# Performance work log

Measured on AMD Instinct MI355X. Metric: run time of the kernel, lower is better.

The kernel has to match this reference:

```python
"""Hybrid decoder trunk with parallel head groups (Hymba-style integration).

Each of DEPTH layers:
  h = RMSNorm(x)
  p = h @ W_in  (one combined input projection; columns split among all head groups)
    short-conv group (4 heads x 64):    y_A = B * causal_dwconv3(C * h_A)
    chunked spatial-gating group (4x64): y_B = u * (tril(W_s) v_chunk + b), chunks of 128
    stick-breaking attention (8 x 64):  y_C = sum_{s<t} beta_ts prod_{s<j<t}(1-beta_tj) v_s
  per-group RMSNorm, concat over head groups -> @ W_out, residual add
  h2 = RMSNorm(x); gated MLP with causal depthwise width-3 conv between up-projection
  and activation; residual add
Final RMSNorm.

Inputs:  x (BATCH, SEQ, D_MODEL) float32 plus per-layer stacked parameters.
Output:  (BATCH, SEQ, D_MODEL).
"""
import math
import jax, jax.numpy as jnp
from jax import lax
import numpy as np

D_MODEL = 1024
BATCH = 1
SEQ = 16384
DEPTH = 4

HEAD_DIM = 64
CONV_HEADS = 4
CONV_WIDTH = CONV_HEADS * HEAD_DIM
SGU_HEADS = 4
SGU_WIDTH = SGU_HEADS * HEAD_DIM
SB_HEADS = 8
SB_WIDTH = SB_HEADS * HEAD_DIM
D_MIX = CONV_WIDTH + SGU_WIDTH + SB_WIDTH
CHUNK = 128
SB_BLOCK = 128
CONV_K = 3
D_FF = 2816
EPS = 1e-6
IN_SIZES = (CONV_WIDTH, CONV_WIDTH, CONV_WIDTH,
            SGU_WIDTH, SGU_WIDTH,
            SB_WIDTH, SB_WIDTH, SB_WIDTH)
IN_COLS = sum(IN_SIZES)
IN_SPLITS = tuple(int(s) for s in np.cumsum(IN_SIZES)[:-1])
OUT_SPLITS = (CONV_WIDTH, CONV_WIDTH + SGU_WIDTH)


def rmsnorm(x, g):
    xf = x.astype(jnp.float32)
    y = xf * lax.rsqrt(jnp.mean(xf * xf, axis=-1, keepdims=True) + EPS)
    return (y * g.astype(jnp.float32)).astype(x.dtype)


def causal_dwconv(x, w):
    S = x.shape[1]
    xp = jnp.pad(x, ((0, 0), (CONV_K - 1, 0), (0, 0)))
    y = w[0] * xp[:, 0:S]
    for i in range(1, CONV_K):
        y = y + w[i] * xp[:, i:i + S]
    return y


def spatial_gating(u, v, g_norm, w_s, b_s):
    Bsz, S, _ = v.shape
    v = rmsnorm(v, g_norm)
    vc = v.reshape(Bsz, S // CHUNK, CHUNK, SGU_HEADS, HEAD_DIM)
    mask = jnp.tril(jnp.ones((CHUNK, CHUNK), dtype=w_s.dtype))
    mixed = jnp.einsum('hts,bcshd->bcthd', w_s * mask, vc)
    mixed = mixed + b_s.T[None, None, :, :, None]
    return u * mixed.reshape(Bsz, S, SGU_WIDTH)


def stick_breaking_attention(q, k, v):
    Bsz, S, H, Dh = q.shape
    f32 = jnp.float32
    q = (q.astype(f32) * (1.0 / math.sqrt(Dh))).transpose(0, 2, 1, 3)
    k = k.astype(f32).transpose(0, 2, 1, 3)
    v = v.astype(f32).transpose(0, 2, 1, 3)
    n_blocks = S // SB_BLOCK
    t_idx = jnp.arange(SB_BLOCK)[:, None]
    s_idx = jnp.arange(SB_BLOCK)[None, :]

    def query_block(i):
        q_blk = lax.dynamic_slice_in_dim(q, i * SB_BLOCK, SB_BLOCK, axis=2)

        def key_step(n, carry):
            acc, log_surv = carry
            j = i - n
            k_blk = lax.dynamic_slice_in_dim(k, j * SB_BLOCK, SB_BLOCK, axis=2)
            v_blk = lax.dynamic_slice_in_dim(v, j * SB_BLOCK, SB_BLOCK, axis=2)
            z = jnp.einsum('bhtd,bhsd->bhts', q_blk, k_blk)
            valid = (j < i) | (s_idx < t_idx)
            log_1mb = jnp.where(valid, jax.nn.log_sigmoid(-z), 0.0)
            suffix = lax.cumsum(log_1mb, axis=3, reverse=True) - log_1mb
            log_w = jax.nn.log_sigmoid(z) + suffix + log_surv[..., None]
            w = jnp.where(valid, jnp.exp(log_w), 0.0)
            acc = acc + jnp.einsum('bhts,bhsd->bhtd', w, v_blk)
            return acc, log_surv + jnp.sum(log_1mb, axis=-1)

        init = (jnp.zeros((Bsz, H, SB_BLOCK, Dh), f32),
                jnp.zeros((Bsz, H, SB_BLOCK), f32))
        acc, _ = lax.fori_loop(0, i + 1, key_step, init)
        return acc

    out = lax.map(query_block, jnp.arange(n_blocks))
    return out.transpose(1, 0, 3, 2, 4).reshape(Bsz, S, H * Dh)


def setup_inputs(seed: int = 0) -> dict:
    key = jax.random.key(seed)
    ks = jax.random.split(key, 16)
    n = jax.random.normal
    f32 = jnp.float32
    return {
        "x": n(ks[0], (BATCH, SEQ, D_MODEL), f32),
        "norm_mix": 1.0 + 0.05 * n(ks[1], (DEPTH, D_MODEL), f32),
        "w_in": n(ks[2], (DEPTH, D_MODEL, IN_COLS), f32) * D_MODEL ** -0.5,
        "conv_w": n(ks[3], (DEPTH, CONV_K, CONV_WIDTH), f32) * CONV_K ** -0.5,
        "sgu_norm": 1.0 + 0.05 * n(ks[4], (DEPTH, SGU_WIDTH), f32),
        "sgu_w": n(ks[5], (DEPTH, SGU_HEADS, CHUNK, CHUNK), f32) * CHUNK ** -0.5,
        "sgu_b": 1.0 + 0.1 * n(ks[6], (DEPTH, SGU_HEADS, CHUNK), f32),
        "out_norm": 1.0 + 0.05 * n(ks[7], (DEPTH, D_MIX), f32),
        "w_out": n(ks[8], (DEPTH, D_MIX, D_MODEL), f32) * D_MIX ** -0.5,
        "norm_ffn": 1.0 + 0.05 * n(ks[9], (DEPTH, D_MODEL), f32),
        "w_up": n(ks[10], (DEPTH, D_MODEL, 2 * D_FF), f32) * D_MODEL ** -0.5,
        "ffn_conv": n(ks[11], (DEPTH, CONV_K, 2 * D_FF), f32) * CONV_K ** -0.5,
        "w_down": n(ks[12], (DEPTH, D_FF, D_MODEL), f32) * D_FF ** -0.5,
        "norm_final": 1.0 + 0.05 * n(ks[13], (D_MODEL,), f32),
    }


def reference(x, norm_mix, w_in, conv_w, sgu_norm, sgu_w, sgu_b, out_norm, w_out,
              norm_ffn, w_up, ffn_conv, w_down, norm_final):
    Bsz, S, _ = x.shape
    for l in range(DEPTH):
        h = rmsnorm(x, norm_mix[l])
        p = h @ w_in[l]
        gb, gc, hc, u, vs, q, k, v = jnp.split(p, IN_SPLITS, axis=-1)
        y_conv = gb * causal_dwconv(gc * hc, conv_w[l])
        y_sgu = spatial_gating(u, vs, sgu_norm[l], sgu_w[l], sgu_b[l])
        y_sb = stick_breaking_attention(
            q.reshape(Bsz, S, SB_HEADS, HEAD_DIM),
            k.reshape(Bsz, S, SB_HEADS, HEAD_DIM),
            v.reshape(Bsz, S, SB_HEADS, HEAD_DIM)).astype(x.dtype)
        g_a, g_b, g_c = jnp.split(out_norm[l], OUT_SPLITS)
        y = jnp.concatenate([rmsnorm(y_conv, g_a), rmsnorm(y_sgu, g_b),
                             rmsnorm(y_sb, g_c)], axis=-1)
        x = x + y @ w_out[l]
        h2 = rmsnorm(x, norm_ffn[l])
        gu = causal_dwconv(h2 @ w_up[l], ffn_conv[l])
        g, up = jnp.split(gu, 2, axis=-1)
        x = x + (jax.nn.silu(g) * up) @ w_down[l]
    return rmsnorm(x, norm_final)
```

## Files before the change

### kernel.hip

```cpp
#include <hip/hip_runtime.h>
#include <hip/hip_cooperative_groups.h>
#include <cstdio>
#include <cstdint>
namespace cg = cooperative_groups;
namespace pg8 {
#define PG8_LAS __attribute__((address_space(3)))
typedef unsigned short bf16_t;
typedef short bf16x8 __attribute__((ext_vector_type(8)));
typedef float f32x4 __attribute__((ext_vector_type(4)));
typedef unsigned u32x4 __attribute__((ext_vector_type(4)));
typedef unsigned u32x2 __attribute__((ext_vector_type(2)));
constexpr int BM = 256, BK = 64, HALF = 128, HTB = HALF * BK * 2  , STAGE_BYTES = 8 * HTB, NXCD = 8, WGM = 8;

__host__ __device__ __forceinline__ int lds_byte(int r, int c) { const int st = (r >> 4) * 2 + (c >> 5), rr = r & 15, cc = c & 31, ob = rr * 64 + cc * 2; return st * 1024 + (ob ^ (((ob >> 9) & 1) << 5)); }
__host__ __device__ __forceinline__ void stage_rc(int b, int& R, int& C) { const int st = b / 1024, sb = b % 1024, swz = sb ^ (((sb >> 9) & 1) << 5); R = (st >> 1) * 16 + swz / 64; C = (st & 1) * 32 + (swz % 64) / 2; }
__host__ __device__ __forceinline__ int perm32(int rho) { const int n = rho >> 4, i = rho & 15; return 8 * (i >> 2) + 4 * n + (i & 3); }

struct Unit { int pm, pn; };
struct Gemm { const bf16_t* A; const bf16_t* Bt; int M, N, K; int arows; };

struct StaticOrder {
    int nM, nN, nwg, G, c;
    __host__ __device__ void init(int M, int N, int G_, int c_) { nM = M / BM; nN = N / BM; nwg = nM * nN; G = G_; c = c_; }
    __host__ __device__ bool next(int i, Unit& u) const {
        const long L = (long)i * G + c; if (L >= nwg) return false;
        int wgid = (int)L; { const int q = nwg / NXCD, r = nwg % NXCD, xcd = wgid % NXCD, off = wgid / NXCD; wgid = (xcd < r ? xcd * (q + 1) : r * (q + 1) + (xcd - r) * q) + off; }
        const int nig = WGM * nN, gid = wgid / nig, fm = gid * WGM, gsz = (nM - fm) < WGM ? (nM - fm) : WGM;
        u.pm = fm + ((wgid % nig) % gsz); u.pn = (wgid % nig) / gsz; return true;
    }
    __device__ __forceinline__ void a_ready(const Unit&) const {}
    __device__ __forceinline__ void done(const Unit&) const {}
};

__device__ __forceinline__ unsigned cvt_pk_bf16(float lo, float hi) { unsigned r; asm volatile("v_cvt_pk_bf16_f32 %0, %1, %2" : "=v"(r) : "v"(lo), "v"(hi)); return r; }
struct EpiScaleBf16 {
    static constexpr bool PERM = true, AFTER_DRAIN = false;
    bf16_t* O; int ldc; const float* part; PG8_LAS float* rsl;
    __device__ __forceinline__ void operator()(const f32x4 (&acc)[2][2][4][2], const Unit& u, int wr, int wc, int fr, int fq) const {
        { const int t = (wr * 4 + wc) * 64 + fq * 16 + fr;
          if (t < 256) { const __attribute__((address_space(1))) f32x4* pp = (const __attribute__((address_space(1))) f32x4*)(part + (size_t)(u.pm * BM + t) * 16); const f32x4 a = pp[0], b = pp[1], c = pp[2], d = pp[3];
              const f32x4 s4 = (a + b) + (c + d); const float ss = (s4[0] + s4[1]) + (s4[2] + s4[3]); rsl[t] = __builtin_amdgcn_rsqf(ss * (1.0f / 1024.0f) + 1e-6f); } }
        asm volatile("s_waitcnt lgkmcnt(0)" ::: "memory"); __builtin_amdgcn_s_barrier(); asm volatile("" ::: "memory");
        const int row0 = u.pm * BM + wr * 64 + fr; const int col0 = u.pn * BM + wc * 32 + 8 * fq;
#pragma unroll
        for (int ai = 0; ai < 2; ++ai)
#pragma unroll
            for (int m = 0; m < 4; ++m) { const int row = row0 + ai * HALF + m * 16;
                const float rs = rsl[ai * HALF + wr * 64 + m * 16 + fr];
                bf16_t* rowp = O + (size_t)row * ldc + col0;
#pragma unroll
                for (int bj = 0; bj < 2; ++bj) { const f32x4 v0 = acc[ai][bj][m][0] * rs, v1 = acc[ai][bj][m][1] * rs;
                    u32x4 w; w.x = cvt_pk_bf16(v0[0], v0[1]); w.y = cvt_pk_bf16(v0[2], v0[3]); w.z = cvt_pk_bf16(v1[0], v1[1]); w.w = cvt_pk_bf16(v1[2], v1[3]);
                    *(__attribute__((address_space(1))) u32x4*)(rowp + bj * HALF) = w; } }
    }
};
struct EpiResid {
    static constexpr bool PERM = true, AFTER_DRAIN = false;
    bf16_t* xb; float* part;
    __device__ __forceinline__ void operator()(const f32x4 (&acc)[2][2][4][2], const Unit& u, int wr, int wc, int fr, int fq) const {
        const int row0 = u.pm * BM + wr * 64 + fr; const int col0 = u.pn * BM + wc * 32 + 8 * fq;
        u32x4 pre[3][2];
#define PG8_RLOAD(g_) do { const size_t o_ = (size_t)(row0 + ((g_) >> 2) * HALF + ((g_) & 3) * 16) * 1024 + col0; \
            pre[(g_) % 3][0] = *(const __attribute__((address_space(1))) u32x4*)(xb + o_); pre[(g_) % 3][1] = *(const __attribute__((address_space(1))) u32x4*)(xb + o_ + HALF); } while (0)
        PG8_RLOAD(0); PG8_RLOAD(1);
#pragma unroll
        for (int g = 0; g < 8; ++g) { const int ai = g >> 2, m = g & 3;
            if (g + 2 < 8) PG8_RLOAD(g + 2);
            asm volatile("" ::: "memory");
            const int row = row0 + ai * HALF + m * 16; const size_t off = (size_t)row * 1024 + col0; float ss = 0.f;
#pragma unroll
            for (int bj = 0; bj < 2; ++bj) { const u32x4 b = pre[g % 3][bj];
                const f32x4 b0 = {__uint_as_float(b.x << 16), __uint_as_float(b.x & 0xffff0000u), __uint_as_float(b.y << 16), __uint_as_float(b.y & 0xffff0000u)};
                const f32x4 b1 = {__uint_as_float(b.z << 16), __uint_as_float(b.z & 0xffff0000u), __uint_as_float(b.w << 16), __uint_as_float(b.w & 0xffff0000u)};
                const f32x4 v0 = acc[ai][bj][m][0] + b0, v1 = acc[ai][bj][m][1] + b1;
                ss += (v0[0] * v0[0] + v0[1] * v0[1]) + (v0[2] * v0[2] + v0[3] * v0[3]) + (v1[0] * v1[0] + v1[1] * v1[1]) + (v1[2] * v1[2] + v1[3] * v1[3]);
                u32x4 w; w.x = cvt_pk_bf16(v0[0], v0[1]); w.y = cvt_pk_bf16(v0[2], v0[3]); w.z = cvt_pk_bf16(v1[0], v1[1]); w.w = cvt_pk_bf16(v1[2], v1[3]);
                *(__attribute__((address_space(1))) u32x4*)(xb + off + bj * HALF) = w; }
            ss += __shfl_xor(ss, 16); ss += __shfl_xor(ss, 32);
            if (fq == 0) ((__attribute__((address_space(1))) float*)part)[(size_t)row * 16 + u.pn * 4 + wc] = ss;
            asm volatile("" ::: "memory"); }
#undef PG8_RLOAD
    }
};
#define PG8_DPP(oldv, srcv, ctrl) __builtin_bit_cast(float, __builtin_amdgcn_update_dpp(__builtin_bit_cast(int, (float)(oldv)), __builtin_bit_cast(int, (float)(srcv)), (ctrl), 0xf, 0xf, false))
#define PG8_ROR(srcv, ctrl) __builtin_bit_cast(float, __builtin_amdgcn_mov_dpp(__builtin_bit_cast(int, (float)(srcv)), (ctrl), 0xf, 0xf, true))
struct EpiGate {
    static constexpr bool PERM = true, AFTER_DRAIN = false;
    bf16_t* Aout; const float* part; const float* fconv; PG8_LAS float* xch;
    __device__ __forceinline__ void operator()(f32x4 (&acc)[2][2][4][2], const Unit& u, int wr, int wc, int fr, int fq) const {
        PG8_LAS float* rsl = xch + 2048;
        { const int t = (wr * 4 + wc) * 64 + fq * 16 + fr;
          if (t < 256) { const int row = u.pm * 254 - 2 + t; const bool ok = row >= 0 && row < 16384; const int rc = ok ? row : 0;
              const __attribute__((address_space(1))) f32x4* pp = (const __attribute__((address_space(1))) f32x4*)(part + (size_t)rc * 16); const f32x4 a = pp[0], b = pp[1], c = pp[2], d = pp[3];
              const f32x4 s4 = (a + b) + (c + d); const float ss = (s4[0] + s4[1]) + (s4[2] + s4[3]);
              rsl[t] = ok ? __builtin_amdgcn_rsqf(ss * (1.0f / 1024.0f) + 1e-6f) : 0.f; } }
        asm volatile("s_waitcnt lgkmcnt(0)" ::: "memory"); __builtin_amdgcn_s_barrier(); asm volatile("" ::: "memory");
        const int ccol = wc * 32 + 8 * fq;
#pragma unroll
        for (int ai = 0; ai < 2; ++ai)
#pragma unroll
            for (int m = 0; m < 4; ++m) { const float rs = rsl[ai * HALF + wr * 64 + m * 16 + fr];
#pragma unroll
                for (int bj = 0; bj < 2; ++bj) { acc[ai][bj][m][0] *= rs; acc[ai][bj][m][1] *= rs; } }
        if (fr >= 14) {
#pragma unroll
            for (int ai = 0; ai < 2; ++ai)
#pragma unroll
                for (int bj = 0; bj < 2; ++bj)
#pragma unroll
                    for (int n = 0; n < 2; ++n) *(PG8_LAS f32x4*)(xch + ((2 * ai + wr) * 2 + (fr & 1)) * 256 + bj * HALF + ccol + 4 * n) = acc[ai][bj][3][n];
        }
        asm volatile("s_waitcnt lgkmcnt(0)" ::: "memory"); __builtin_amdgcn_s_barrier(); asm volatile("" ::: "memory");
        const int ch0 = u.pn * HALF + ccol;
#pragma unroll
        for (int ai = 0; ai < 2; ++ai) {
            const int grp = 2 * ai + wr;
#pragma unroll
            for (int n = 0; n < 2; ++n) {
                asm volatile("" ::: "memory");
                const float* fw = fconv + ch0 + 4 * n;
                const f32x4 wg0 = *(const __attribute__((address_space(1))) f32x4*)(fw), wg1 = *(const __attribute__((address_space(1))) f32x4*)(fw + 5632), wg2 = *(const __attribute__((address_space(1))) f32x4*)(fw + 2 * 5632);
                const f32x4 wu0 = *(const __attribute__((address_space(1))) f32x4*)(fw + 2816), wu1 = *(const __attribute__((address_space(1))) f32x4*)(fw + 5632 + 2816), wu2 = *(const __attribute__((address_space(1))) f32x4*)(fw + 2 * 5632 + 2816);
                f32x4 xpg = {0.f, 0.f, 0.f, 0.f}, xpu = {0.f, 0.f, 0.f, 0.f};
                if (grp > 0) { xpg = *(const PG8_LAS f32x4*)(xch + ((grp - 1) * 2 + (fr & 1)) * 256 + ccol + 4 * n); xpu = *(const PG8_LAS f32x4*)(xch + ((grp - 1) * 2 + (fr & 1)) * 256 + HALF + ccol + 4 * n); }
#pragma unroll
                for (int m = 0; m < 4; ++m) {
                    float o[4];
#pragma unroll
                    for (int j = 0; j < 4; ++j) {
                        const float xg = acc[ai][0][m][n][j], xu = acc[ai][1][m][n][j];
                        const float pg = m > 0 ? acc[ai][0][m > 0 ? m - 1 : 0][n][j] : xpg[j], pu = m > 0 ? acc[ai][1][m > 0 ? m - 1 : 0][n][j] : xpu[j];
                        const float g1 = PG8_DPP(PG8_ROR(pg, 0x121), xg, 0x111), g2 = PG8_DPP(PG8_ROR(pg, 0x122), xg, 0x112);
                        const float u1 = PG8_DPP(PG8_ROR(pu, 0x121), xu, 0x111), u2 = PG8_DPP(PG8_ROR(pu, 0x122), xu, 0x112);
                        const float Gv = wg0[j] * g2 + wg1[j] * g1 + wg2[j] * xg, Uv = wu0[j] * u2 + wu1[j] * u1 + wu2[j] * xu;
                        o[j] = Gv * __builtin_amdgcn_rcpf(1.0f + __expf(-Gv)) * Uv; }
                    const int r = ai * HALF + wr * 64 + m * 16 + fr, row = u.pm * 254 - 2 + r;
                    u32x2 w; w.x = cvt_pk_bf16(o[0], o[1]); w.y = cvt_pk_bf16(o[2], o[3]);
                    if (r >= 2 && row < 16384) *(__attribute__((address_space(1))) u32x2*)(Aout + (size_t)row * 2816 + ch0 + 4 * n) = w; }
            }
        }
    }
};
template <class Epi, class Sched, bool ALIGN_EPI = false, bool SP2 = false>
__device__ __forceinline__ void gemm_phase(PG8_LAS unsigned char* lds, const Gemm g, const Sched& S, const Epi& E) {
    int tid = threadIdx.x; asm volatile("" : "+v"(tid));
    const int wid = __builtin_amdgcn_readfirstlane(tid >> 6), lane = tid & 63, wr = wid >> 2, wc = wid & 3, fr = lane & 15, fq = lane >> 4;
    const int K = g.K, nt = K / BK;
    unsigned voffA[2], voffB[2];
#pragma unroll
    for (int i = 0; i < 2; ++i) { int R, C; stage_rc(tid * 16 + i * 8192, R, C); const int Rb = Epi::PERM ? ((R & ~31) + perm32(R & 31)) : R;
        voffA[i] = (unsigned)(R * K + C) * 2u; voffB[i] = (unsigned)(Rb * K + C) * 2u; }
    const size_t kstep = (size_t)(BK * 2);
    const size_t hstep = (size_t)HALF * K * 2;
    const size_t tstep = 2 * hstep;
    const size_t tstepA = (size_t)g.arows * K * 2;
    const unsigned ldsw = (unsigned)wid * 1024u;
    const int aoff = lds_byte(wr * 64 + fr, fq * 8), boff = lds_byte(wc * 32 + fr, fq * 8);
#define PG8_SA(b, h) (((b) * 2 + (h)) * HTB)
#define PG8_SB(b, h) ((4 + (b) * 2 + (h)) * HTB)
#define PG8_STAGE(bufoff, gbase, voff) do { _Pragma("unroll") for (int _i = 0; _i < 2; ++_i) \
        __builtin_amdgcn_global_load_lds((const unsigned*)((const char*)(gbase) + (voff)[_i]), (PG8_LAS unsigned*)(lds + (bufoff) + ldsw + _i * 8192), 16, 0, 0); } while (0)
#define PG8_LDA(dst, b, h) do { _Pragma("unroll") for (int m = 0; m < 4; ++m) _Pragma("unroll") for (int k = 0; k < 2; ++k) dst[m][k] = *(const PG8_LAS bf16x8*)(lds + PG8_SA(b, h) + aoff + m * 2048 + k * 1024); } while (0)
#define PG8_LDB(dst, b, h) do { _Pragma("unroll") for (int n = 0; n < 2; ++n) _Pragma("unroll") for (int k = 0; k < 2; ++k) dst[n][k] = *(const PG8_LAS bf16x8*)(lds + PG8_SB(b, h) + boff + n * 2048 + k * 1024); } while (0)
#define PG8_MMA(ai, bj, At, Bt) do { __builtin_amdgcn_s_setprio(1); _Pragma("unroll") for (int m = 0; m < 4; ++m) _Pragma("unroll") for (int n = 0; n < 2; ++n) _Pragma("unroll") for (int k = 0; k < 2; ++k) \
        acc[ai][bj][m][n] = __builtin_amdgcn_mfma_f32_16x16x32_bf16(Bt[n][k], At[m][k], acc[ai][bj][m][n], 0, 0, 0); __builtin_amdgcn_s_setprio(0); } while (0)
#define PG8_WAIT_V(n) asm volatile("s_waitcnt vmcnt(" #n ")" ::: "memory")
#define PG8_WAIT_L(n) asm volatile("s_waitcnt lgkmcnt(" #n ")" ::: "memory")
#define PG8_BAR __builtin_amdgcn_s_barrier()
#define PG8_SCHED __builtin_amdgcn_sched_barrier(0)
    Unit cur, nxt; int ui = 0;
    if (!S.next(0, cur)) return;
    f32x4 acc[2][2][4][2];
#pragma unroll
    for (int a = 0; a < 2; ++a)
#pragma unroll
        for (int b = 0; b < 2; ++b)
#pragma unroll
            for (int m = 0; m < 4; ++m)
#pragma unroll
                for (int n = 0; n < 2; ++n) acc[a][b][m][n] = (f32x4){0.f, 0.f, 0.f, 0.f};
    bf16x8 At[4][2], B0[2][2], B1[2][2];
    const char* cA = (const char*)g.A + (size_t)cur.pm * tstepA; const char* cB = (const char*)g.Bt + (size_t)cur.pn * tstep;
    S.a_ready(cur);
    if constexpr (SP2) {
        PG8_STAGE(PG8_SB(0, 0), cB, voffB); PG8_STAGE(PG8_SB(0, 1), cB + hstep, voffB); PG8_STAGE(PG8_SA(0, 0), cA, voffA); PG8_STAGE(PG8_SA(0, 1), cA + hstep, voffA);
        if (wr == 1) PG8_BAR;
        PG8_WAIT_V(2); PG8_BAR;
        PG8_STAGE(PG8_SB(1, 0), cB + kstep, voffB); PG8_STAGE(PG8_SA(1, 0), cA + kstep, voffA); PG8_STAGE(PG8_SB(1, 1), cB + hstep + kstep, voffB);
        PG8_WAIT_V(6); PG8_BAR;
    } else {
        PG8_STAGE(PG8_SB(0, 0), cB, voffB); PG8_STAGE(PG8_SA(0, 0), cA, voffA); PG8_STAGE(PG8_SB(0, 1), cB + hstep, voffB); PG8_STAGE(PG8_SA(0, 1), cA + hstep, voffA);
        if (wr == 1) PG8_BAR;
        PG8_WAIT_V(4); PG8_BAR;
        PG8_STAGE(PG8_SB(1, 0), cB + kstep, voffB); PG8_STAGE(PG8_SA(1, 0), cA + kstep, voffA); PG8_STAGE(PG8_SB(1, 1), cB + hstep + kstep, voffB);
        PG8_WAIT_V(6); PG8_BAR;
    }
    for (;;) {
        const bool has_next = S.next(ui + 1, nxt);
        const char* nA = has_next ? (const char*)g.A + (size_t)nxt.pm * tstepA : cA; const char* nB = has_next ? (const char*)g.Bt + (size_t)nxt.pn * tstep : cB;
        for (int t = 0; t < nt; t += 2) {
            const bool last = (t == nt - 2);
            const char* a1 = cA + (size_t)(t + 1) * kstep;
            const char* a2 = last ? nA : cA + (size_t)(t + 2) * kstep; const char* b2 = last ? nB : cB + (size_t)(t + 2) * kstep;
            const char* a3 = a2 + kstep; const char* b3 = b2 + kstep;
            if (last && has_next) S.a_ready(nxt);
            if constexpr (SP2) {
            PG8_LDB(B0, 0, 0); PG8_LDB(B1, 0, 1); PG8_SCHED; PG8_LDA(At, 0, 0); PG8_STAGE(PG8_SA(1, 1), a1 + hstep, voffA);
            PG8_WAIT_V(8); PG8_WAIT_L(0); PG8_BAR; PG8_MMA(0, 0, At, B0); PG8_MMA(0, 1, At, B1); PG8_BAR; PG8_SCHED;
            PG8_LDA(At, 0, 1); PG8_STAGE(PG8_SB(0, 0), b2, voffB); PG8_STAGE(PG8_SB(0, 1), b2 + hstep, voffB); PG8_STAGE(PG8_SA(0, 0), a2, voffA);
            PG8_WAIT_V(8); PG8_WAIT_L(0); PG8_BAR; PG8_MMA(1, 0, At, B0); PG8_MMA(1, 1, At, B1); PG8_BAR; PG8_SCHED;
            PG8_LDB(B0, 1, 0); PG8_LDB(B1, 1, 1); PG8_SCHED; PG8_LDA(At, 1, 0); PG8_STAGE(PG8_SA(0, 1), a2 + hstep, voffA);
            PG8_WAIT_V(8); PG8_WAIT_L(0); PG8_BAR; PG8_MMA(0, 0, At, B0); PG8_MMA(0, 1, At, B1); PG8_BAR; PG8_SCHED;
            PG8_LDA(At, 1, 1); PG8_STAGE(PG8_SB(1, 0), b3, voffB); PG8_STAGE(PG8_SB(1, 1), b3 + hstep, voffB); PG8_STAGE(PG8_SA(1, 0), a3, voffA);
            PG8_WAIT_V(8); PG8_WAIT_L(0); PG8_BAR; PG8_MMA(1, 0, At, B0); PG8_MMA(1, 1, At, B1); PG8_BAR; PG8_SCHED;
            } else {
            PG8_LDB(B0, 0, 0); PG8_SCHED; PG8_LDA(At, 0, 0); PG8_STAGE(PG8_SA(1, 1), a1 + hstep, voffA);
            PG8_WAIT_L(8); PG8_BAR; PG8_WAIT_L(0); PG8_MMA(0, 0, At, B0); PG8_BAR; PG8_SCHED;
            PG8_LDB(B1, 0, 1); PG8_STAGE(PG8_SB(0, 0), b2, voffB);
            PG8_BAR; PG8_WAIT_L(0); PG8_MMA(0, 1, At, B1); PG8_BAR;
            PG8_LDA(At, 0, 1); PG8_STAGE(PG8_SA(0, 0), a2, voffA);
            PG8_BAR; PG8_WAIT_L(0); PG8_MMA(1, 0, At, B0); PG8_BAR; PG8_SCHED;
            PG8_STAGE(PG8_SB(0, 1), b2 + hstep, voffB);
            PG8_WAIT_V(6); PG8_BAR; PG8_MMA(1, 1, At, B1); PG8_BAR;
            PG8_LDB(B0, 1, 0); PG8_SCHED; PG8_LDA(At, 1, 0); PG8_STAGE(PG8_SA(0, 1), a2 + hstep, voffA);
            PG8_WAIT_L(8); PG8_BAR; PG8_WAIT_L(0); PG8_MMA(0, 0, At, B0); PG8_BAR; PG8_SCHED;
            PG8_LDB(B1, 1, 1); PG8_STAGE(PG8_SB(1, 0), b3, voffB);
            PG8_BAR; PG8_WAIT_L(0); PG8_MMA(0, 1, At, B1); PG8_BAR;
            PG8_LDA(At, 1, 1); PG8_STAGE(PG8_SA(1, 0), a3, voffA);
            PG8_BAR; PG8_WAIT_L(0); PG8_MMA(1, 0, At, B0); PG8_BAR; PG8_SCHED;
            PG8_STAGE(PG8_SB(1, 1), b3 + hstep, voffB);
            PG8_WAIT_V(6); PG8_BAR; PG8_MMA(1, 1, At, B1); PG8_BAR;
            }
        }
        if constexpr (ALIGN_EPI) { if (wr == 0) PG8_BAR; }
        if constexpr (!Epi::AFTER_DRAIN) { E(acc, cur, wr, wc, fr, fq); S.done(cur); }
        if (!has_next) break;
#pragma unroll
        for (int a = 0; a < 2; ++a)
#pragma unroll
            for (int b = 0; b < 2; ++b)
#pragma unroll
                for (int m = 0; m < 4; ++m)
#pragma unroll
                    for (int n = 0; n < 2; ++n) acc[a][b][m][n] = (f32x4){0.f, 0.f, 0.f, 0.f};
        cur = nxt; cA = nA; cB = nB; ++ui;
        if constexpr (ALIGN_EPI) { if (wr == 1) PG8_BAR; }
    }
    PG8_WAIT_V(0);
    if constexpr (!ALIGN_EPI) { if (wr == 0) PG8_BAR; }
    PG8_BAR;
    if constexpr (Epi::AFTER_DRAIN) { E.fused(acc, cur, wr, wc, fr, fq, lds, wid, lane); S.done(cur); }
#undef PG8_SA
#undef PG8_SB
#undef PG8_STAGE
#undef PG8_LDA
#undef PG8_LDB
#undef PG8_MMA
#undef PG8_WAIT_V
#undef PG8_WAIT_L
#undef PG8_BAR
#undef PG8_SCHED
}
}
constexpr int S = 16384, DM = 1024, DEPTH = 4, NIN = 2816, DFF = 2816, NUP = 5632;
constexpr float EPS = 1e-6f;
constexpr int NWAVES = 8, NTHR = 512;
constexpr size_t MiB = 1u << 20;
constexpr size_t WS_WIN = 1 * MiB, WS_WOUT = 23 * MiB, WS_WUP = 31 * MiB, WS_WDN = 75 * MiB;
constexpr size_t WS_PART = 97 * MiB;
constexpr size_t WS_XB = 98 * MiB + 4096;
constexpr size_t WS_P = 131 * MiB;
constexpr size_t WS_Y = 219 * MiB;
constexpr size_t WS_GU = 131 * MiB;
constexpr size_t WS_A = 219 * MiB;
constexpr size_t WS_END = 307 * MiB;
constexpr int LDS_BYTES = 147456;
#define LAS __attribute__((address_space(3)))
typedef unsigned short bf16;
typedef unsigned v4u __attribute__((ext_vector_type(4)));
typedef unsigned v2u __attribute__((ext_vector_type(2)));
typedef float f32x4 __attribute__((ext_vector_type(4)));
typedef float f32x16 __attribute__((ext_vector_type(16)));
typedef short bf16x8 __attribute__((ext_vector_type(8)));
#define LDS_WAIT() asm volatile("s_waitcnt lgkmcnt(0)" ::: "memory")
__device__ __forceinline__ unsigned pk2(float lo, float hi) { return pg8::cvt_pk_bf16(lo, hi); }
__device__ __forceinline__ float bflo(unsigned u) { return __uint_as_float(u << 16); }
__device__ __forceinline__ float bfhi(unsigned u) { return __uint_as_float(u & 0xffff0000u); }
__device__ __forceinline__ float bf1(bf16 v) { return __uint_as_float((unsigned)v << 16); }
#define WS_DPP(v, ctrl) __builtin_bit_cast(float, __builtin_amdgcn_update_dpp(0, __builtin_bit_cast(int, (float)(v)), (ctrl), 0xf, 0xf, true))
__device__ __forceinline__ float wave_sum(float v) {
    v += WS_DPP(v, 0xB1); v += WS_DPP(v, 0x4E); v += WS_DPP(v, 0x141); v += WS_DPP(v, 0x140);
    const int iv = __builtin_bit_cast(int, v);
    const float a = __builtin_bit_cast(float, __builtin_amdgcn_readlane(iv, 0)), b = __builtin_bit_cast(float, __builtin_amdgcn_readlane(iv, 16));
    const float c = __builtin_bit_cast(float, __builtin_amdgcn_readlane(iv, 32)), d = __builtin_bit_cast(float, __builtin_amdgcn_readlane(iv, 48));
    return (a + b) + (c + d);
}

__device__ __forceinline__ void cvt_item(const float* W, int K, int N, bf16* WT, const float* gain, int mode, LAS float* scr, int item, int lane) {
    const int nblk = N / 32, kb = item / nblk, nb = item % nblk, k0 = 64 * kb, n0 = 32 * nb;
    float wv[32];
#pragma unroll
    for (int i = 0; i < 32; ++i) { const int kk = 2 * i + (lane >> 5); wv[i] = ((const __attribute__((address_space(1))) float*)W)[(size_t)(k0 + kk) * N + n0 + (lane & 31)]; }
#pragma unroll
    for (int i = 0; i < 32; ++i) { const int kk = 2 * i + (lane >> 5); const float g = gain ? ((const __attribute__((address_space(1))) float*)gain)[k0 + kk] : 1.0f; scr[kk * 33 + (lane & 31)] = wv[i] * g; }
    LDS_WAIT(); asm volatile("" ::: "memory");
    const float cs = (mode == 1 && n0 >= 1280 && n0 < 1792) ? 0.125f * 1.4426950408889634f : 1.0f;
    int rb = n0;
    if (mode == 2) { rb = (n0 < DFF) ? 256 * (n0 / 128) + (n0 % 128) : 256 * ((n0 - DFF) / 128) + 128 + ((n0 - DFF) % 128); }
    const int c = lane & 7;
#pragma unroll
    for (int j = 0; j < 4; ++j) { const int n = (lane >> 3) + 8 * j; const LAS float* s = scr + (8 * c) * 33 + n;
        v4u o; o.x = pk2(s[0 * 33] * cs, s[1 * 33] * cs); o.y = pk2(s[2 * 33] * cs, s[3 * 33] * cs); o.z = pk2(s[4 * 33] * cs, s[5 * 33] * cs); o.w = pk2(s[6 * 33] * cs, s[7 * 33] * cs);
        *(__attribute__((address_space(1))) v4u*)(WT + (size_t)(rb + n) * K + k0 + 8 * c) = o; }
    LDS_WAIT(); asm volatile("" ::: "memory");
}

typedef __attribute__((address_space(1))) unsigned gu32;
#define XB_TMO      128
#define XB_XCNT(j)  (256  + 64 * (j))
#define XB_XSUB(j)  (1280 + 64 * (j))
#define XB_XGEN(j)  (2304 + 64 * (j))
#define XB_TOP      3328
#define XB_TOPGEN   3392
#define XCD_BAR_WORDS 3456
#define XB_SPIN_CAP (1u << 18)

__device__ __forceinline__ unsigned xb_ld(unsigned* p)              { return __hip_atomic_load(p, __ATOMIC_RELAXED, __HIP_MEMORY_SCOPE_AGENT); }
__device__ __forceinline__ unsigned xb_add(unsigned* p, unsigned v) { return __hip_atomic_fetch_add(p, v, __ATOMIC_RELAXED, __HIP_MEMORY_SCOPE_AGENT); }
__device__ __forceinline__ unsigned xb_xcc_id() { return (unsigned)__builtin_amdgcn_s_getreg((3 << 11) | 20) & 0xFu; }
#define XB_SPIN(cond, bar) do { unsigned _sp = 0; while (cond) { __builtin_amdgcn_s_sleep(1); \
    if ((++_sp & 255u) == 0u) { if (xb_ld(&(bar)[XB_TMO])) break; if (_sp > XB_SPIN_CAP) { atomicAdd(&(bar)[XB_TMO], 1u); break; } } } } while (0)

struct XcdBarrier {
    unsigned* bar; unsigned x;
    volatile LAS unsigned* st;
};

__device__ __forceinline__ XcdBarrier xcd_barrier_post(unsigned* bar, volatile LAS unsigned* st) {
    XcdBarrier b; b.bar = bar; b.x = xb_xcc_id(); b.st = st;
    if (threadIdx.x == 0) (void)xb_add(&bar[XB_XCNT(b.x)], 1u);
    return b;
}
__device__ __forceinline__ void xcd_barrier_complete(unsigned* bar, unsigned x, unsigned& nloc, unsigned& nx) {
    const unsigned G = gridDim.x * gridDim.y * gridDim.z;
    unsigned sum, cnt, mine, sp = 0u;
    for (;;) {
        sum = 0u; cnt = 0u; mine = 0u;
#pragma unroll
        for (unsigned j = 0; j < 16; ++j) { const unsigned c = xb_ld(&bar[XB_XCNT(j)]); sum += c; cnt += (c > 0u) ? 1u : 0u; mine = (j == x) ? c : mine; }
        if (sum == G) break;
        __builtin_amdgcn_s_sleep(1);
        if ((++sp & 255u) == 0u) { if (xb_ld(&bar[XB_TMO])) break; if (sp > XB_SPIN_CAP) { atomicAdd(&bar[XB_TMO], 1u); break; } }
    }
    nloc = mine > 0u ? mine : 1u; nx = cnt > 0u ? cnt : 1u;
}

__device__ __forceinline__ void xcd_barrier(const XcdBarrier& b) {
    asm volatile("s_waitcnt vmcnt(0)" ::: "memory");
    __syncthreads();
    if (threadIdx.x == 0) {
        unsigned* bar = b.bar;
        __builtin_amdgcn_s_waitcnt(0);
        unsigned nloc = b.st[0], nx = b.st[1];
        if (nloc == 0u) { xcd_barrier_complete(bar, b.x, nloc, nx); b.st[0] = nloc; b.st[1] = nx; }
        const unsigned old = xb_add(&bar[XB_XSUB(b.x)], 1u);
        const unsigned gen = old / nloc;
        if (old + 1u == (gen + 1u) * nloc) {
            __builtin_amdgcn_fence(__ATOMIC_RELEASE, "agent");
            asm volatile("s_waitcnt vmcnt(0)" ::: "memory");
            const unsigned og = xb_add(&bar[XB_TOP], 1u);
            const unsigned tg = og / nx;
            if (og + 1u == (tg + 1u) * nx) xb_add(&bar[XB_TOPGEN], 1u);
            else XB_SPIN(xb_ld(&bar[XB_TOPGEN]) == tg, bar);
            __builtin_amdgcn_fence(__ATOMIC_ACQUIRE, "agent");
            xb_add(&bar[XB_XGEN(b.x)], 1u);
            asm volatile("s_waitcnt vmcnt(0)" ::: "memory");
        } else {
            XB_SPIN(xb_ld(&bar[XB_XGEN(b.x)]) == gen, bar);
            __builtin_amdgcn_fence(__ATOMIC_ACQUIRE, "agent");
            asm volatile("s_waitcnt vmcnt(0)" ::: "memory");
        }
    }
    __syncthreads();
}

struct CvtSrc { const float *w_in, *w_out, *w_up, *w_down, *norm_mix, *out_norm, *norm_ffn; bf16 *Win_t, *Wout_t, *Wup_t, *Wdn_t; };
__device__ __forceinline__ void cvt_layer_item(const CvtSrc& c, int l, int r, LAS float* scr, int lane) {
    const float* W; bf16* WT; const float* gain; int K, N, mode;
    if (r < 1408) { W = c.w_in + (size_t)l * DM * NIN; K = DM; N = NIN; WT = c.Win_t + (size_t)l * NIN * DM; gain = c.norm_mix + l * DM; mode = 1; }
    else if (r < 1920) { r -= 1408; W = c.w_out + (size_t)l * DM * DM; K = DM; N = DM; WT = c.Wout_t + (size_t)l * DM * DM; gain = c.out_norm + l * DM; mode = 0; }
    else if (r < 4736) { r -= 1920; W = c.w_up + (size_t)l * DM * NUP; K = DM; N = NUP; WT = c.Wup_t + (size_t)l * NUP * DM; gain = c.norm_ffn + l * DM; mode = 2; }
    else { r -= 4736; W = c.w_down + (size_t)l * DFF * DM; K = DFF; N = DM; WT = c.Wdn_t + (size_t)l * DM * DFF; gain = nullptr; mode = 0; }
    cvt_item(W, K, N, WT, gain, mode, scr, r, lane);
}
__device__ __forceinline__ const float* ldptr(const volatile LAS unsigned* PT, int k) {
    const unsigned lo = __builtin_amdgcn_readfirstlane(PT[2 * k]), hi = __builtin_amdgcn_readfirstlane(PT[2 * k + 1]);
    return (const float*)(const __attribute__((address_space(1))) float*)(((unsigned long long)hi << 32) | lo);
}
struct Args { const float* in[14]; float* out; unsigned char* ws; };

__device__ __forceinline__ void norm_store_rows(const LAS float* tile, bf16* Y, int t0, int coff, int wave, int lane) {
#pragma unroll 2
    for (int i = 0; i < 8; ++i) { const int r = wave * 8 + i; const f32x4 v = *(const LAS f32x4*)(tile + r * 260 + lane * 4);
        const float ss = wave_sum((v[0] * v[0] + v[1] * v[1]) + (v[2] * v[2] + v[3] * v[3]));
        const float rs = __builtin_amdgcn_rsqf(ss * (1.0f / 256.0f) + EPS);
        v2u o; o.x = pk2(v[0] * rs, v[1] * rs); o.y = pk2(v[2] * rs, v[3] * rs);
        *(__attribute__((address_space(1))) v2u*)(Y + (size_t)(t0 + r) * DM + coff + lane * 4) = o; }
}

__device__ __forceinline__ void mixer_unit(LAS unsigned char* lds, int unit, const bf16* P, bf16* Y, const float* conv_w, const float* sgu_norm, const float* sgu_w, const float* sgu_b, int tid, int wave, int lane) {
    const int t0 = unit * 64;
    asm volatile("" : "+v"(tid), "+v"(lane));
    LAS bf16* vnT = (LAS bf16*)lds;
    LAS float* tile = (LAS float*)(lds + 69632);
    LAS float* sm_ss = (LAS float*)(lds + 69632 + 66560);
    {
        const int hd = wave, r = lane & 31, h = lane >> 5;
        const int pr = (r & 0x13) | ((r & 4) << 1) | ((r & 8) >> 1);
        LAS bf16* Vt = (LAS bf16*)(lds + wave * 5120);
        bf16x8 atri[2];
#pragma unroll
        for (int sI = 0; sI < 2; ++sI) { v4u t;
            t.x = ((16 * sI + 8 * h + 0 > pr) ? 0x3F80u : 0u) | ((16 * sI + 8 * h + 1 > pr) ? 0x3F800000u : 0u); t.y = ((16 * sI + 8 * h + 2 > pr) ? 0x3F80u : 0u) | ((16 * sI + 8 * h + 3 > pr) ? 0x3F800000u : 0u);
            t.z = ((16 * sI + 8 * h + 4 > pr) ? 0x3F80u : 0u) | ((16 * sI + 8 * h + 5 > pr) ? 0x3F800000u : 0u); t.w = ((16 * sI + 8 * h + 6 > pr) ? 0x3F80u : 0u) | ((16 * sI + 8 * h + 7 > pr) ? 0x3F800000u : 0u);
            atri[sI] = __builtin_bit_cast(bf16x8, t); }
        f32x16 oacc[2][2];
        bf16x8 kfn[4]; v4u vvn[4];
        { const bf16* kp = P + (size_t)(t0 + 32 + pr) * NIN + 1792 + hd * 64 + 8 * h;
#pragma unroll
          for (int ks = 0; ks < 4; ++ks) kfn[ks] = *(const __attribute__((address_space(1))) bf16x8*)(kp + 16 * ks);
#pragma unroll
          for (int i = 0; i < 4; ++i) vvn[i] = *(const __attribute__((address_space(1))) v4u*)(P + (size_t)(t0 + 32 + (lane >> 3) + 8 * i) * NIN + 2304 + hd * 64 + 8 * (lane & 7)); }
        LAS bf16x8* Qs = (LAS bf16x8*)(lds + 40960 + wave * 8192);
#pragma unroll
        for (int ks = 0; ks < 4; ++ks) { Qs[ks * 64 + lane] = *(const __attribute__((address_space(1))) bf16x8*)(P + (size_t)(t0 + r) * NIN + 1280 + hd * 64 + 16 * ks + 8 * h); Qs[(4 + ks) * 64 + lane] = *(const __attribute__((address_space(1))) bf16x8*)(P + (size_t)(t0 + 32 + r) * NIN + 1280 + hd * 64 + 16 * ks + 8 * h); }
#pragma unroll
        for (int a = 0; a < 2; ++a)
#pragma unroll
            for (int b = 0; b < 2; ++b) oacc[a][b] = (f32x16){};
        float lsA = 0.f, lsB = 0.f; bool actA = true, actB = true;
#define SB_CHAIN(Z, O0, O1, LS, DIAGV) do { \
            f32x16 cin; float Lv[16]; \
            _Pragma("unroll") for (int jj = 0; jj < 16; ++jj) { const float zz = Z[jj]; const float ex = __builtin_amdgcn_exp2f(-fabsf(zz)); const float lsig = fminf(zz, 0.f) - __builtin_amdgcn_logf(1.0f + ex); \
                Lv[jj] = lsig - zz; cin[jj] = lsig + LS; } \
            if (DIAGV) { _Pragma("unroll") for (int jj = 0; jj < 16; ++jj) { const int keyl = 16 * (jj >> 3) + 8 * h + (jj & 7); Lv[jj] = (keyl < r) ? Lv[jj] : 0.f; } } \
            float rowsum = 0.f; unsigned lh[8], ll[8]; \
            _Pragma("unroll") for (int j = 0; j < 16; j += 2) { rowsum += Lv[j] + Lv[j + 1]; \
                const unsigned hp = pk2(Lv[j], Lv[j + 1]); lh[j >> 1] = hp; ll[j >> 1] = pk2(Lv[j] - bflo(hp), Lv[j + 1] - bfhi(hp)); } \
            const bf16x8 bh0 = __builtin_bit_cast(bf16x8, (v4u){lh[0], lh[1], lh[2], lh[3]}), bh1 = __builtin_bit_cast(bf16x8, (v4u){lh[4], lh[5], lh[6], lh[7]}); \
            const bf16x8 bl0 = __builtin_bit_cast(bf16x8, (v4u){ll[0], ll[1], ll[2], ll[3]}), bl1 = __builtin_bit_cast(bf16x8, (v4u){ll[4], ll[5], ll[6], ll[7]}); \
            f32x16 lw = __builtin_amdgcn_mfma_f32_32x32x16_bf16(atri[0], bh0, cin, 0, 0, 0); \
            lw = __builtin_amdgcn_mfma_f32_32x32x16_bf16(atri[1], bh1, lw, 0, 0, 0); \
            lw = __builtin_amdgcn_mfma_f32_32x32x16_bf16(atri[0], bl0, lw, 0, 0, 0); \
            lw = __builtin_amdgcn_mfma_f32_32x32x16_bf16(atri[1], bl1, lw, 0, 0, 0); \
// ... 261 lines not shown
```

Measured before the change: 1.985 ms.

## Permute A-tile rows in gate GEMM so conv neighbors stay lane-local

For the FFN up-projection GEMM with the fused causal conv and SiLU gating epilogue, rows of the A tile are permuted on load so that each lane holds four consecutive sequence rows across its m fragments. The width-3 causal conv can then use in-register neighbors plus a single DPP shift per tap pair, replacing the earlier rotate-plus-DPP sequence. The row scales are fetched as one vector LDS load, and only one lane row writes halo values to LDS. This relies on the row-permutation mapping being consistent between loads, halo exchange and output stores.

```diff
diff --git a/kernel.hip b/kernel.hip
--- a/kernel.hip
+++ b/kernel.hip
@@ -34,7 +34,7 @@
 
 __device__ __forceinline__ unsigned cvt_pk_bf16(float lo, float hi) { unsigned r; asm volatile("v_cvt_pk_bf16_f32 %0, %1, %2" : "=v"(r) : "v"(lo), "v"(hi)); return r; }
 struct EpiScaleBf16 {
-    static constexpr bool PERM = true, AFTER_DRAIN = false;
+    static constexpr bool PERM = true, AFTER_DRAIN = false, PERMA = false;
     bf16_t* O; int ldc; const float* part; PG8_LAS float* rsl;
     __device__ __forceinline__ void operator()(const f32x4 (&acc)[2][2][4][2], const Unit& u, int wr, int wc, int fr, int fq) const {
         { const int t = (wr * 4 + wc) * 64 + fq * 16 + fr;
@@ -55,7 +55,7 @@
     }
 };
 struct EpiResid {
-    static constexpr bool PERM = true, AFTER_DRAIN = false;
+    static constexpr bool PERM = true, AFTER_DRAIN = false, PERMA = false;
     bf16_t* xb; float* part;
     __device__ __forceinline__ void operator()(const f32x4 (&acc)[2][2][4][2], const Unit& u, int wr, int wc, int fr, int fq) const {
         const int row0 = u.pm * BM + wr * 64 + fr; const int col0 = u.pn * BM + wc * 32 + 8 * fq;
@@ -83,9 +83,8 @@
     }
 };
 #define PG8_DPP(oldv, srcv, ctrl) __builtin_bit_cast(float, __builtin_amdgcn_update_dpp(__builtin_bit_cast(int, (float)(oldv)), __builtin_bit_cast(int, (float)(srcv)), (ctrl), 0xf, 0xf, false))
-#define PG8_ROR(srcv, ctrl) __builtin_bit_cast(float, __builtin_amdgcn_mov_dpp(__builtin_bit_cast(int, (float)(srcv)), (ctrl), 0xf, 0xf, true))
 struct EpiGate {
-    static constexpr bool PERM = true, AFTER_DRAIN = false;
+    static constexpr bool PERM = true, AFTER_DRAIN = false, PERMA = true;
     bf16_t* Aout; const float* part; const float* fconv; PG8_LAS float* xch;
     __device__ __forceinline__ void operator()(f32x4 (&acc)[2][2][4][2], const Unit& u, int wr, int wc, int fr, int fq) const {
         PG8_LAS float* rsl = xch + 2048;
@@ -97,18 +96,18 @@
         asm volatile("s_waitcnt lgkmcnt(0)" ::: "memory"); __builtin_amdgcn_s_barrier(); asm volatile("" ::: "memory");
         const int ccol = wc * 32 + 8 * fq;
 #pragma unroll
-        for (int ai = 0; ai < 2; ++ai)
-#pragma unroll
-            for (int m = 0; m < 4; ++m) { const float rs = rsl[ai * HALF + wr * 64 + m * 16 + fr];
-#pragma unroll
-                for (int bj = 0; bj < 2; ++bj) { acc[ai][bj][m][0] *= rs; acc[ai][bj][m][1] *= rs; } }
-        if (fr >= 14) {
+        for (int ai = 0; ai < 2; ++ai) { const f32x4 rs4 = *(const PG8_LAS f32x4*)(rsl + ai * HALF + wr * 64 + 4 * fr);
+#pragma unroll
+            for (int m = 0; m < 4; ++m)
+#pragma unroll
+                for (int bj = 0; bj < 2; ++bj) { acc[ai][bj][m][0] *= rs4[m]; acc[ai][bj][m][1] *= rs4[m]; } }
+        if (fr == 15) {
 #pragma unroll
             for (int ai = 0; ai < 2; ++ai)
 #pragma unroll
                 for (int bj = 0; bj < 2; ++bj)
 #pragma unroll
-                    for (int n = 0; n < 2; ++n) *(PG8_LAS f32x4*)(xch + ((2 * ai + wr) * 2 + (fr & 1)) * 256 + bj * HALF + ccol + 4 * n) = acc[ai][bj][3][n];
+                    for (int n = 0; n < 2; ++n) { *(PG8_LAS f32x4*)(xch + ((2 * ai + wr) * 2 + 0) * 256 + bj * HALF + ccol + 4 * n) = acc[ai][bj][2][n]; *(PG8_LAS f32x4*)(xch + ((2 * ai + wr) * 2 + 1) * 256 + bj * HALF + ccol + 4 * n) = acc[ai][bj][3][n]; }
         }
         asm volatile("s_waitcnt lgkmcnt(0)" ::: "memory"); __builtin_amdgcn_s_barrier(); asm volatile("" ::: "memory");
         const int ch0 = u.pn * HALF + ccol;
@@ -121,21 +120,23 @@
                 const float* fw = fconv + ch0 + 4 * n;
                 const f32x4 wg0 = *(const __attribute__((address_space(1))) f32x4*)(fw), wg1 = *(const __attribute__((address_space(1))) f32x4*)(fw + 5632), wg2 = *(const __attribute__((address_space(1))) f32x4*)(fw + 2 * 5632);
                 const f32x4 wu0 = *(const __attribute__((address_space(1))) f32x4*)(fw + 2816), wu1 = *(const __attribute__((address_space(1))) f32x4*)(fw + 5632 + 2816), wu2 = *(const __attribute__((address_space(1))) f32x4*)(fw + 2 * 5632 + 2816);
-                f32x4 xpg = {0.f, 0.f, 0.f, 0.f}, xpu = {0.f, 0.f, 0.f, 0.f};
-                if (grp > 0) { xpg = *(const PG8_LAS f32x4*)(xch + ((grp - 1) * 2 + (fr & 1)) * 256 + ccol + 4 * n); xpu = *(const PG8_LAS f32x4*)(xch + ((grp - 1) * 2 + (fr & 1)) * 256 + HALF + ccol + 4 * n); }
-#pragma unroll
-                for (int m = 0; m < 4; ++m) {
-                    float o[4];
-#pragma unroll
-                    for (int j = 0; j < 4; ++j) {
-                        const float xg = acc[ai][0][m][n][j], xu = acc[ai][1][m][n][j];
-                        const float pg = m > 0 ? acc[ai][0][m > 0 ? m - 1 : 0][n][j] : xpg[j], pu = m > 0 ? acc[ai][1][m > 0 ? m - 1 : 0][n][j] : xpu[j];
-                        const float g1 = PG8_DPP(PG8_ROR(pg, 0x121), xg, 0x111), g2 = PG8_DPP(PG8_ROR(pg, 0x122), xg, 0x112);
-                        const float u1 = PG8_DPP(PG8_ROR(pu, 0x121), xu, 0x111), u2 = PG8_DPP(PG8_ROR(pu, 0x122), xu, 0x112);
-                        const float Gv = wg0[j] * g2 + wg1[j] * g1 + wg2[j] * xg, Uv = wu0[j] * u2 + wu1[j] * u1 + wu2[j] * xu;
-                        o[j] = Gv * __builtin_amdgcn_rcpf(1.0f + __expf(-Gv)) * Uv; }
-                    const int r = ai * HALF + wr * 64 + m * 16 + fr, row = u.pm * 254 - 2 + r;
-                    u32x2 w; w.x = cvt_pk_bf16(o[0], o[1]); w.y = cvt_pk_bf16(o[2], o[3]);
+                f32x4 g62 = {0.f, 0.f, 0.f, 0.f}, g63 = g62, u62 = g62, u63 = g62;
+                if (grp > 0) { const PG8_LAS float* xb_ = xch + ((grp - 1) * 2) * 256 + ccol + 4 * n;
+                    g62 = *(const PG8_LAS f32x4*)(xb_); g63 = *(const PG8_LAS f32x4*)(xb_ + 256); u62 = *(const PG8_LAS f32x4*)(xb_ + HALF); u63 = *(const PG8_LAS f32x4*)(xb_ + 256 + HALF); }
+                float o[4][4];
+#pragma unroll
+                for (int j = 0; j < 4; ++j) {
+                    const float g0 = acc[ai][0][0][n][j], g1 = acc[ai][0][1][n][j], g2 = acc[ai][0][2][n][j], g3 = acc[ai][0][3][n][j];
+                    const float u0 = acc[ai][1][0][n][j], u1 = acc[ai][1][1][n][j], u2 = acc[ai][1][2][n][j], u3 = acc[ai][1][3][n][j];
+                    const float gm1 = PG8_DPP(g63[j], g3, 0x111), gm2 = PG8_DPP(g62[j], g2, 0x111);
+                    const float um1 = PG8_DPP(u63[j], u3, 0x111), um2 = PG8_DPP(u62[j], u2, 0x111);
+                    const float G0 = wg0[j] * gm2 + wg1[j] * gm1 + wg2[j] * g0, G1 = wg0[j] * gm1 + wg1[j] * g0 + wg2[j] * g1, G2 = wg0[j] * g0 + wg1[j] * g1 + wg2[j] * g2, G3 = wg0[j] * g1 + wg1[j] * g2 + wg2[j] * g3;
+                    const float U0 = wu0[j] * um2 + wu1[j] * um1 + wu2[j] * u0, U1 = wu0[j] * um1 + wu1[j] * u0 + wu2[j] * u1, U2 = wu0[j] * u0 + wu1[j] * u1 + wu2[j] * u2, U3 = wu0[j] * u1 + wu1[j] * u2 + wu2[j] * u3;
+                    o[0][j] = G0 * __builtin_amdgcn_rcpf(1.0f + __expf(-G0)) * U0; o[1][j] = G1 * __builtin_amdgcn_rcpf(1.0f + __expf(-G1)) * U1;
+                    o[2][j] = G2 * __builtin_amdgcn_rcpf(1.0f + __expf(-G2)) * U2; o[3][j] = G3 * __builtin_amdgcn_rcpf(1.0f + __expf(-G3)) * U3; }
+#pragma unroll
+                for (int m = 0; m < 4; ++m) { const int r = ai * HALF + wr * 64 + 4 * fr + m, row = u.pm * 254 - 2 + r;
+                    u32x2 w; w.x = cvt_pk_bf16(o[m][0], o[m][1]); w.y = cvt_pk_bf16(o[m][2], o[m][3]);
                     if (r >= 2 && row < 16384) *(__attribute__((address_space(1))) u32x2*)(Aout + (size_t)row * 2816 + ch0 + 4 * n) = w; }
             }
         }
@@ -149,7 +150,8 @@
     unsigned voffA[2], voffB[2];
 #pragma unroll
     for (int i = 0; i < 2; ++i) { int R, C; stage_rc(tid * 16 + i * 8192, R, C); const int Rb = Epi::PERM ? ((R & ~31) + perm32(R & 31)) : R;
-        voffA[i] = (unsigned)(R * K + C) * 2u; voffB[i] = (unsigned)(Rb * K + C) * 2u; }
+        const int Ra = Epi::PERMA ? ((R & ~63) + 4 * (R & 15) + ((R >> 4) & 3)) : R;
+        voffA[i] = (unsigned)(Ra * K + C) * 2u; voffB[i] = (unsigned)(Rb * K + C) * 2u; }
     const size_t kstep = (size_t)(BK * 2);
     const size_t hstep = (size_t)HALF * K * 2;
     const size_t tstep = 2 * hstep;
```

Result: no change. 1.984 ms (-0.1%).
